# Kernel optimization log

Measured on AMD Instinct MI355X. Metric: run time of the kernel, lower is better.

Reference implementation:

```python
"""One inference step (prompt group + sample group, shared weights) of a gated-parallel hybrid decoder trunk.

Per layer (DEPTH layers, all weights carry a leading DEPTH axis):
  mod = silu(c) @ w_ada + b_ada -> (shift1, scale1, gate1, shift2, scale2, gate2), each (B, D_MODEL)
  Token-mixing sub-layer on h = RMSNorm(x)*(1+scale1)+shift1:
    z = h @ w_in   (single combined input projection, columns split as
        [conf_value D_CONF | conf_glu_gate D_CONF | rnn_x D_RNN | rnn_gate D_RNN | merge_gate_A D_MODEL | merge_gate_B D_MODEL])
    A: Conformer conv module: GLU -> causal depthwise conv (width 31) -> LayerNorm over channels -> swish -> w_conf_out
    B: Hawk RG-LRU: causal depthwise conv (width 4) -> block-diagonal gates r_t, i_t ->
       h_t = a_t*h_{t-1} + sqrt(1-a_t^2)*(i_t*x_t), a_t = sigmoid(L)^(8 r_t) -> * gelu(rnn_gate) -> w_rnn_out
    merged = sigmoid(merge_gate_A)*A + sigmoid(merge_gate_B)*B ; x += gate1 * (merged @ w_out)
  Channel-mixing sub-layer on h = RMSNorm(x)*(1+scale2)+shift2:
    u = h @ w_up (B,T,2*D_FF) -> causal depthwise conv (width 3) -> gelu(gate half) * value half -> w_down ; x += gate2 * ffn
Final RMSNorm.

Inputs:
  x_prompt (BATCH, SEQ, D_MODEL), x_sample (DEC_BATCH, DEC_SEQ, D_MODEL)
  state_conf_conv (DEPTH, DEC_BATCH, CONF_K-1, D_CONF)   last GLU-output rows fed to the width-31 conv
  state_rnn_conv  (DEPTH, DEC_BATCH, RNN_K-1, D_RNN)     last rnn_x rows fed to the width-4 conv
  state_rnn_h     (DEPTH, DEC_BATCH, D_RNN)              RG-LRU hidden state
  state_ffn_conv  (DEPTH, DEC_BATCH, FFN_K-1, 2*D_FF)    last up-projected rows fed to the width-3 conv
  c_prompt (BATCH, D_MODEL), c_sample (DEC_BATCH, D_MODEL), then weights.
Output tuple:
  (y_prompt (BATCH, SEQ, D_MODEL), y_sample (DEC_BATCH, DEC_SEQ, D_MODEL),
   new_conf_conv_prompt (DEPTH, BATCH, CONF_K-1, D_CONF), new_rnn_conv_prompt (DEPTH, BATCH, RNN_K-1, D_RNN),
   new_rnn_h_prompt (DEPTH, BATCH, D_RNN), new_ffn_conv_prompt (DEPTH, BATCH, FFN_K-1, 2*D_FF),
   new_conf_conv_sample (DEPTH, DEC_BATCH, CONF_K-1, D_CONF), new_rnn_conv_sample (DEPTH, DEC_BATCH, RNN_K-1, D_RNN),
   new_rnn_h_sample (DEPTH, DEC_BATCH, D_RNN), new_ffn_conv_sample (DEPTH, DEC_BATCH, FFN_K-1, 2*D_FF))
"""
import jax, jax.numpy as jnp
from jax import lax

D_MODEL = 1024
BATCH = 8
SEQ = 2048
DEPTH = 1
DEC_BATCH = 128
DEC_SEQ = 8

D_CONF = D_MODEL
CONF_K = 31
D_RNN = 5 * D_MODEL // 4
RNN_BLOCKS = 8
RNN_BLK = D_RNN // RNN_BLOCKS
RNN_K = 4
LRU_C = 8.0
D_FF = 3 * D_MODEL
FFN_K = 3
N_MOD = 6
EPS = 1e-6
IN_SPLITS = [D_CONF, 2 * D_CONF, 2 * D_CONF + D_RNN, 2 * D_CONF + 2 * D_RNN, 2 * D_CONF + 2 * D_RNN + D_MODEL]
D_IN = 2 * D_CONF + 2 * D_RNN + 2 * D_MODEL


def _rmsnorm(x, g):
    xf = x.astype(jnp.float32)
    y = xf * lax.rsqrt(jnp.mean(xf * xf, axis=-1, keepdims=True) + EPS) * g.astype(jnp.float32)
    return y.astype(x.dtype)


def _layernorm(x, g, b):
    xf = x.astype(jnp.float32)
    mu = jnp.mean(xf, axis=-1, keepdims=True)
    var = jnp.mean(jnp.square(xf - mu), axis=-1, keepdims=True)
    y = (xf - mu) * lax.rsqrt(var + EPS) * g.astype(jnp.float32) + b.astype(jnp.float32)
    return y.astype(x.dtype)


def _causal_dwconv(buf, u, w, b):
    """buf (B,K-1,C) past inputs, u (B,T,C), w (K,C), b (C,) -> (out (B,T,C), new buf (B,K-1,C))."""
    k = w.shape[0]
    t = u.shape[1]
    full = jnp.concatenate([buf.astype(u.dtype), u], axis=1)
    out = full[:, 0:t] * w[0]
    for j in range(1, k):
        out = out + full[:, j:j + t] * w[j]
    return out + b, full[:, t:]


def _linear_scan(a, bx, h0):
    """h_t = a_t * h_{t-1} + bx_t over positions. a, bx (B,T,C) f32; h0 (B,C) f32."""
    def step(h, ab):
        a_t, b_t = ab
        h = a_t * h + b_t
        return h, h
    h_last, hs = lax.scan(step, h0, (jnp.swapaxes(a, 0, 1), jnp.swapaxes(bx, 0, 1)))
    return jnp.swapaxes(hs, 0, 1), h_last


def _layer(x, c, conf_buf, rconv_buf, h0, ffn_buf, p):
    bsz, t, _ = x.shape
    mod = jax.nn.silu(c) @ p["w_ada"] + p["b_ada"]
    shift1, scale1, gate1, shift2, scale2, gate2 = [m[:, None, :] for m in jnp.split(mod, N_MOD, axis=-1)]

    h = _rmsnorm(x, p["g_norm1"]) * (1 + scale1) + shift1
    z = h @ p["w_in"]
    conf_v, conf_g, rnn_x, rnn_gate, mg_a, mg_b = jnp.split(z, IN_SPLITS, axis=-1)

    u = conf_v * jax.nn.sigmoid(conf_g)
    u, new_conf_buf = _causal_dwconv(conf_buf, u, p["w_conf_dw"], p["b_conf_dw"])
    u = jax.nn.silu(_layernorm(u, p["g_conf_ln"], p["b_conf_ln"]))
    y_a = u @ p["w_conf_out"]

    xr, new_rconv_buf = _causal_dwconv(rconv_buf, rnn_x, p["w_rnn_conv"], p["b_rnn_conv"])
    xb = xr.reshape(bsz, t, RNN_BLOCKS, RNN_BLK)
    r = jax.nn.sigmoid((jnp.einsum("btgi,gij->btgj", xb, p["w_rg"]).reshape(bsz, t, D_RNN) + p["b_rg"]).astype(jnp.float32))
    ig = jax.nn.sigmoid((jnp.einsum("btgi,gij->btgj", xb, p["w_ig"]).reshape(bsz, t, D_RNN) + p["b_ig"]).astype(jnp.float32))
    log_a = -LRU_C * r * jax.nn.softplus(-p["lru_lambda"].astype(jnp.float32))
    a = jnp.exp(log_a)
    mult = jnp.sqrt(-jnp.expm1(2.0 * log_a))
    bx = mult * ig * xr.astype(jnp.float32)
    hs, h_last = _linear_scan(a, bx, h0.astype(jnp.float32))
    y_b = (hs.astype(x.dtype) * jax.nn.gelu(rnn_gate)) @ p["w_rnn_out"]

    merged = jax.nn.sigmoid(mg_a) * y_a + jax.nn.sigmoid(mg_b) * y_b
    x = x + gate1 * (merged @ p["w_out"])

    h = _rmsnorm(x, p["g_norm2"]) * (1 + scale2) + shift2
    up = h @ p["w_up"]
    up, new_ffn_buf = _causal_dwconv(ffn_buf, up, p["w_ffn_dw"], p["b_ffn_dw"])
    g, v = jnp.split(up, 2, axis=-1)
    x = x + gate2 * ((jax.nn.gelu(g) * v) @ p["w_down"])
    return x, new_conf_buf, new_rconv_buf, h_last.astype(x.dtype), new_ffn_buf


def setup_inputs(seed: int = 0) -> dict:
    key = jax.random.key(seed)
    ks = jax.random.split(key, 40)
    f32 = jnp.float32
    nrm = lambda k, shape, scale: jax.random.normal(k, shape, f32) * scale
    L = DEPTH
    u_a = jax.random.uniform(ks[0], (L, D_RNN), f32, 0.9, 0.999)
    s = u_a ** (1.0 / LRU_C)
    lru_lambda = jnp.log(s / (1.0 - s))
    return {
        "x_prompt": nrm(ks[1], (BATCH, SEQ, D_MODEL), 1.0),
        "x_sample": nrm(ks[2], (DEC_BATCH, DEC_SEQ, D_MODEL), 1.0),
        "state_conf_conv": nrm(ks[3], (L, DEC_BATCH, CONF_K - 1, D_CONF), 0.5),
        "state_rnn_conv": nrm(ks[4], (L, DEC_BATCH, RNN_K - 1, D_RNN), 0.5),
        "state_rnn_h": nrm(ks[5], (L, DEC_BATCH, D_RNN), 0.5),
        "state_ffn_conv": nrm(ks[6], (L, DEC_BATCH, FFN_K - 1, 2 * D_FF), 0.5),
        "c_prompt": nrm(ks[7], (BATCH, D_MODEL), 1.0),
        "c_sample": nrm(ks[8], (DEC_BATCH, D_MODEL), 1.0),
        "w_ada": nrm(ks[9], (L, D_MODEL, N_MOD * D_MODEL), 0.5 * D_MODEL ** -0.5),
        "b_ada": nrm(ks[10], (L, N_MOD * D_MODEL), 0.02),
        "g_norm1": 1.0 + nrm(ks[11], (L, D_MODEL), 0.02),
        "w_in": nrm(ks[12], (L, D_MODEL, D_IN), D_MODEL ** -0.5),
        "w_conf_dw": nrm(ks[13], (L, CONF_K, D_CONF), CONF_K ** -0.5),
        "b_conf_dw": nrm(ks[14], (L, D_CONF), 0.02),
        "g_conf_ln": 1.0 + nrm(ks[15], (L, D_CONF), 0.02),
        "b_conf_ln": nrm(ks[16], (L, D_CONF), 0.02),
        "w_conf_out": nrm(ks[17], (L, D_CONF, D_MODEL), D_CONF ** -0.5),
        "w_rnn_conv": nrm(ks[18], (L, RNN_K, D_RNN), RNN_K ** -0.5),
        "b_rnn_conv": nrm(ks[19], (L, D_RNN), 0.02),
        "w_rg": nrm(ks[20], (L, RNN_BLOCKS, RNN_BLK, RNN_BLK), RNN_BLK ** -0.5),
        "b_rg": nrm(ks[21], (L, D_RNN), 0.02),
        "w_ig": nrm(ks[22], (L, RNN_BLOCKS, RNN_BLK, RNN_BLK), RNN_BLK ** -0.5),
        "b_ig": nrm(ks[23], (L, D_RNN), 0.02),
        "lru_lambda": lru_lambda,
        "w_rnn_out": nrm(ks[24], (L, D_RNN, D_MODEL), D_RNN ** -0.5),
        "w_out": nrm(ks[25], (L, D_MODEL, D_MODEL), D_MODEL ** -0.5),
        "g_norm2": 1.0 + nrm(ks[26], (L, D_MODEL), 0.02),
        "w_up": nrm(ks[27], (L, D_MODEL, 2 * D_FF), D_MODEL ** -0.5),
        "w_ffn_dw": nrm(ks[28], (L, FFN_K, 2 * D_FF), FFN_K ** -0.5),
        "b_ffn_dw": nrm(ks[29], (L, 2 * D_FF), 0.02),
        "w_down": nrm(ks[30], (L, D_FF, D_MODEL), D_FF ** -0.5),
        "g_final": 1.0 + nrm(ks[31], (D_MODEL,), 0.02),
    }


def reference(x_prompt, x_sample, state_conf_conv, state_rnn_conv, state_rnn_h, state_ffn_conv,
              c_prompt, c_sample, w_ada, b_ada, g_norm1, w_in, w_conf_dw, b_conf_dw, g_conf_ln,
              b_conf_ln, w_conf_out, w_rnn_conv, b_rnn_conv, w_rg, b_rg, w_ig, b_ig, lru_lambda,
              w_rnn_out, w_out, g_norm2, w_up, w_ffn_dw, b_ffn_dw, w_down, g_final):
    bp = x_prompt.shape[0]
    dt = x_prompt.dtype
    xp, xs = x_prompt, x_sample
    conf_p, rconv_p, h_p, ffn_p = [], [], [], []
    conf_s, rconv_s, h_s, ffn_s = [], [], [], []
    for l in range(DEPTH):
        p = {"w_ada": w_ada[l], "b_ada": b_ada[l], "g_norm1": g_norm1[l], "w_in": w_in[l],
             "w_conf_dw": w_conf_dw[l], "b_conf_dw": b_conf_dw[l], "g_conf_ln": g_conf_ln[l],
             "b_conf_ln": b_conf_ln[l], "w_conf_out": w_conf_out[l], "w_rnn_conv": w_rnn_conv[l],
             "b_rnn_conv": b_rnn_conv[l], "w_rg": w_rg[l], "b_rg": b_rg[l], "w_ig": w_ig[l],
             "b_ig": b_ig[l], "lru_lambda": lru_lambda[l], "w_rnn_out": w_rnn_out[l],
             "w_out": w_out[l], "g_norm2": g_norm2[l], "w_up": w_up[l], "w_ffn_dw": w_ffn_dw[l],
             "b_ffn_dw": b_ffn_dw[l], "w_down": w_down[l]}
        xp, cb, rb, hl, fb = _layer(
            xp, c_prompt,
            jnp.zeros((bp, CONF_K - 1, D_CONF), dt), jnp.zeros((bp, RNN_K - 1, D_RNN), dt),
            jnp.zeros((bp, D_RNN), dt), jnp.zeros((bp, FFN_K - 1, 2 * D_FF), dt), p)
        conf_p.append(cb); rconv_p.append(rb); h_p.append(hl); ffn_p.append(fb)
        xs, cb, rb, hl, fb = _layer(
            xs, c_sample, state_conf_conv[l], state_rnn_conv[l], state_rnn_h[l], state_ffn_conv[l], p)
        conf_s.append(cb); rconv_s.append(rb); h_s.append(hl); ffn_s.append(fb)
    y_prompt = _rmsnorm(xp, g_final)
    y_sample = _rmsnorm(xs, g_final)
    return (y_prompt, y_sample,
            jnp.stack(conf_p), jnp.stack(rconv_p), jnp.stack(h_p), jnp.stack(ffn_p),
            jnp.stack(conf_s), jnp.stack(rconv_s), jnp.stack(h_s), jnp.stack(ffn_s))
```

## Files before the change

kernel.hip:

```cpp
#include <hip/hip_runtime.h>
#include <hip/hip_cooperative_groups.h>
#include <cstdio>
namespace cg = cooperative_groups;

#define LAS __attribute__((address_space(3)))
typedef unsigned short bf16_t;
typedef short bf16x8 __attribute__((ext_vector_type(8)));
typedef float f32x4 __attribute__((ext_vector_type(4)));
typedef float f32x2 __attribute__((ext_vector_type(2)));
typedef unsigned u32x4 __attribute__((ext_vector_type(4)));
typedef unsigned u32x2 __attribute__((ext_vector_type(2)));

constexpr int MP = 16384, MS = 1024, MT = MP + MS;
constexpr int DM = 1024, DC = 1024, DR = 1280, DFF = 3072, DIN = 6656, NMOD = 6144, NBATCH = 136;
constexpr int SEQ = 2048, DSEQ = 8;
constexpr float EPS = 1e-6f;
constexpr int NTHREADS = 512, NWAVES = 8;
#ifndef REP_PHASE
#define REP_PHASE -1
#endif
#define REPS(k) ((REP_PHASE == (k)) ? 2 : 1)

constexpr size_t A1K = (size_t)MT * 1024 * 2, A1280 = (size_t)MT * 1280 * 2;
constexpr size_t WS_WIN = 0;
// ... 39 lines not shown
constexpr size_t O_FFN_S = O_H_S + (size_t)128 * 1280;
constexpr size_t O_END = O_FFN_S + (size_t)128 * 2 * 6144;

constexpr int LDS_STAGE = 131072, LDS_EXCH = 8192, LDS_CW = LDS_STAGE + LDS_EXCH, LDS_BARW = LDS_CW + 4096, LDS_BYTES = LDS_BARW + 16;

struct Params { const float* in[32]; float* out; unsigned char* ws; };

typedef __bf16 bf16x2_t __attribute__((ext_vector_type(2)));
__device__ __forceinline__ unsigned pk_bf16(float lo, float hi) { const f32x2 v = {lo, hi}; const bf16x2_t b = __builtin_convertvector(v, bf16x2_t); return __builtin_bit_cast(unsigned, b); }
__device__ __forceinline__ float bf_lo(unsigned w) { return __uint_as_float(w << 16); }
__device__ __forceinline__ float bf_hi(unsigned w) { return __uint_as_float(w & 0xffff0000u); }
__device__ __forceinline__ float sigmoidf_(float x) { return __builtin_amdgcn_rcpf(1.0f + __expf(-x)); }
__device__ __forceinline__ float siluf_(float x) { return x * sigmoidf_(x); }
__device__ __forceinline__ float gelu_tanh(float x) { const float u = 1.5957691216057308f * (x + 0.044715f * x * x * x); return x * sigmoidf_(u); }
__device__ __forceinline__ f32x2 sigmoid2(f32x2 x) { const f32x2 t = x * (-1.4426950408889634f); f32x2 e; e.x = __builtin_amdgcn_exp2f(t.x); e.y = __builtin_amdgcn_exp2f(t.y);
    const f32x2 d = e + 1.0f; f32x2 r; r.x = __builtin_amdgcn_rcpf(d.x); r.y = __builtin_amdgcn_rcpf(d.y); return r; }
__device__ __forceinline__ f32x2 gelu2(f32x2 x) {
    const f32x2 t = x * ((x * x) * (-0.10294324f) + (-2.3022082f)); f32x2 e; e.x = __builtin_amdgcn_exp2f(t.x); e.y = __builtin_amdgcn_exp2f(t.y);
    const f32x2 d = e + 1.0f; f32x2 r; r.x = __builtin_amdgcn_rcpf(d.x); r.y = __builtin_amdgcn_rcpf(d.y); return x * r; }
__device__ __forceinline__ float wave_sum(float v) {
#pragma unroll
    for (int o = 1; o < 64; o <<= 1) v += __shfl_xor(v, o);
    return v;
}
__device__ __forceinline__ int batch_of_row(int r) { return r < MP ? (r >> 11) : 8 + ((r - MP) >> 3); }
__device__ __forceinline__ int opaque_tid() { int t = threadIdx.x; asm volatile("" : "+v"(t)); return t; }
#define LDS_FENCE() asm volatile("s_waitcnt lgkmcnt(0)" ::: "memory")

namespace pg8 {
constexpr int BM = 256, BK = 64, HALF = 128, HTB = HALF * BK * 2, STAGE_BYTES = 8 * HTB, NXCD = 8, WGM = 8;
__host__ __device__ __forceinline__ int lds_byte(int r, int c) { const int st = (r >> 4) * 2 + (c >> 5), rr = r & 15, cc = c & 31, ob = rr * 64 + cc * 2; return st * 1024 + (ob ^ (((ob >> 9) & 1) << 5)); }
__host__ __device__ __forceinline__ void stage_rc(int b, int& R, int& C) { const int st = b / 1024, sb = b % 1024, swz = sb ^ (((sb >> 9) & 1) << 5); R = (st >> 1) * 16 + swz / 64; C = (st & 1) * 32 + (swz % 64) / 2; }
__host__ __device__ __forceinline__ int perm32(int rho) { const int n = rho >> 4, i = rho & 15; return 8 * (i >> 2) + 4 * n + (i & 3); }
struct Unit { int pm, pn; };
struct Gemm { const bf16_t* A; const bf16_t* Bt; int M, N, K; };
struct StaticOrder {
    int nM, nN, nwg, G, c;
    __device__ void init(int M, int N, int G_, int c_) { nM = M / BM; nN = N / BM; nwg = nM * nN; G = G_; c = c_; }
    __device__ bool next(int i, Unit& u) const {
        const long L = (long)i * G + c; if (L >= nwg) return false;
        int wgid = (int)L; { const int q = nwg / NXCD, r = nwg % NXCD, xcd = wgid % NXCD, off = wgid / NXCD; wgid = (xcd < r ? xcd * (q + 1) : r * (q + 1) + (xcd - r) * q) + off; }
        const int nig = WGM * nN, gid = wgid / nig, fm = gid * WGM, gsz = (nM - fm) < WGM ? (nM - fm) : WGM;
        u.pm = fm + ((wgid % nig) % gsz); u.pn = (wgid % nig) / gsz; return true;
    }
};

template <class Epi>
__device__ __forceinline__ void gemm_phase(LAS unsigned char* lds, const Gemm g, const StaticOrder& S, const Epi& E) {
    int tid_ = threadIdx.x; asm volatile("" : "+v"(tid_));
    const int tid = tid_, wid = __builtin_amdgcn_readfirstlane(tid >> 6), lane = tid & 63, wr = wid >> 2, wc = wid & 3, fr = lane & 15, fq = lane >> 4;
    const int K = g.K, nt = K / BK;
    unsigned voffA[2], voffB[2];
#pragma unroll
    for (int i = 0; i < 2; ++i) { int R, C; stage_rc(tid * 16 + i * 8192, R, C); const int Rb = Epi::PERM ? ((R & ~31) + perm32(R & 31)) : R;
        voffA[i] = (unsigned)(R * K + C) * 2u; voffB[i] = (unsigned)(Rb * K + C) * 2u; }
    const size_t kstep = (size_t)(BK * 2);
    const size_t hstep = (size_t)HALF * K * 2;
    const size_t tstep = 2 * hstep;
    const unsigned ldsw = (unsigned)wid * 1024u;
    const int aoff = lds_byte(wr * 64 + fr, fq * 8), boff = lds_byte(wc * 32 + fr, fq * 8);
#define PG8_SA(b, h) (((b) * 2 + (h)) * HTB)
#define PG8_SB(b, h) ((4 + (b) * 2 + (h)) * HTB)
#define PG8_STAGE(bufoff, gbase, voff) do { _Pragma("unroll") for (int _i = 0; _i < 2; ++_i) \
        __builtin_amdgcn_global_load_lds((const unsigned*)((const char*)(gbase) + (voff)[_i]), (LAS unsigned*)(lds + (bufoff) + ldsw + _i * 8192), 16, 0, 0); } while (0)
#define PG8_LDA(dst, b, h) do { _Pragma("unroll") for (int m = 0; m < 4; ++m) _Pragma("unroll") for (int k = 0; k < 2; ++k) dst[m][k] = *(const LAS bf16x8*)(lds + PG8_SA(b, h) + aoff + m * 2048 + k * 1024); } while (0)
#define PG8_LDB(dst, b, h) do { _Pragma("unroll") for (int n = 0; n < 2; ++n) _Pragma("unroll") for (int k = 0; k < 2; ++k) dst[n][k] = *(const LAS bf16x8*)(lds + PG8_SB(b, h) + boff + n * 2048 + k * 1024); } while (0)
#define PG8_MMA(ai, bj, At, Bt) do { __builtin_amdgcn_s_setprio(1); _Pragma("unroll") for (int m = 0; m < 4; ++m) _Pragma("unroll") for (int n = 0; n < 2; ++n) _Pragma("unroll") for (int k = 0; k < 2; ++k) \
        acc[ai][bj][m][n] = __builtin_amdgcn_mfma_f32_16x16x32_bf16(Bt[n][k], At[m][k], acc[ai][bj][m][n], 0, 0, 0); __builtin_amdgcn_s_setprio(0); } while (0)
#define PG8_WAIT_V(n) asm volatile("s_waitcnt vmcnt(" #n ")" ::: "memory")
#define PG8_WAIT_L(n) asm volatile("s_waitcnt lgkmcnt(" #n ")" ::: "memory")
#define PG8_BAR __builtin_amdgcn_s_barrier()
#define PG8_SCHED __builtin_amdgcn_sched_barrier(0)
    Unit cur, nxt; int ui = 0;
    if (!S.next(0, cur)) return;
    f32x4 acc[2][2][4][2];
#pragma unroll
    for (int a = 0; a < 2; ++a)
#pragma unroll
        for (int b = 0; b < 2; ++b)
#pragma unroll
            for (int m = 0; m < 4; ++m)
#pragma unroll
                for (int n = 0; n < 2; ++n) acc[a][b][m][n] = (f32x4){0.f, 0.f, 0.f, 0.f};
    bf16x8 At[4][2], B0[2][2], B1[2][2];
    const char* cA = (const char*)g.A + (size_t)cur.pm * tstep; const char* cB = (const char*)g.Bt + (size_t)cur.pn * tstep;
    PG8_STAGE(PG8_SB(0, 0), cB, voffB); PG8_STAGE(PG8_SA(0, 0), cA, voffA); PG8_STAGE(PG8_SB(0, 1), cB + hstep, voffB); PG8_STAGE(PG8_SA(0, 1), cA + hstep, voffA);
    if (wr == 1) PG8_BAR;
    PG8_WAIT_V(4); PG8_BAR;
    PG8_STAGE(PG8_SB(1, 0), cB + kstep, voffB); PG8_STAGE(PG8_SA(1, 0), cA + kstep, voffA); PG8_STAGE(PG8_SB(1, 1), cB + hstep + kstep, voffB);
    PG8_WAIT_V(6); PG8_BAR;
    for (;;) {
        const bool has_next = S.next(ui + 1, nxt);
        const char* nA = has_next ? (const char*)g.A + (size_t)nxt.pm * tstep : cA; const char* nB = has_next ? (const char*)g.Bt + (size_t)nxt.pn * tstep : cB;
        for (int t = 0; t < nt; t += 2) {
            const bool last = (t == nt - 2);
            const char* a1 = cA + (size_t)(t + 1) * kstep;
            const char* a2 = last ? nA : cA + (size_t)(t + 2) * kstep; const char* b2 = last ? nB : cB + (size_t)(t + 2) * kstep;
            const char* a3 = a2 + kstep; const char* b3 = b2 + kstep;
            PG8_LDB(B0, 0, 0); PG8_SCHED; PG8_LDA(At, 0, 0); PG8_STAGE(PG8_SA(1, 1), a1 + hstep, voffA);
            PG8_WAIT_L(8); PG8_BAR; PG8_WAIT_L(0); PG8_MMA(0, 0, At, B0); PG8_BAR; PG8_SCHED;
            PG8_LDB(B1, 0, 1); PG8_STAGE(PG8_SB(0, 0), b2, voffB);
            PG8_BAR; PG8_WAIT_L(0); PG8_MMA(0, 1, At, B1); PG8_BAR;
            PG8_LDA(At, 0, 1); PG8_STAGE(PG8_SA(0, 0), a2, voffA);
            PG8_BAR; PG8_WAIT_L(0); PG8_MMA(1, 0, At, B0); PG8_BAR; PG8_SCHED;
            PG8_STAGE(PG8_SB(0, 1), b2 + hstep, voffB);
            PG8_WAIT_V(6); PG8_BAR; PG8_MMA(1, 1, At, B1); PG8_BAR;
            PG8_LDB(B0, 1, 0); PG8_SCHED; PG8_LDA(At, 1, 0); PG8_STAGE(PG8_SA(0, 1), a2 + hstep, voffA);
            PG8_WAIT_L(8); PG8_BAR; PG8_WAIT_L(0); PG8_MMA(0, 0, At, B0); PG8_BAR; PG8_SCHED;
            PG8_LDB(B1, 1, 1); PG8_STAGE(PG8_SB(1, 0), b3, voffB);
            PG8_BAR; PG8_WAIT_L(0); PG8_MMA(0, 1, At, B1); PG8_BAR;
            PG8_LDA(At, 1, 1); PG8_STAGE(PG8_SA(1, 0), a3, voffA);
            PG8_BAR; PG8_WAIT_L(0); PG8_MMA(1, 0, At, B0); PG8_BAR; PG8_SCHED;
            PG8_STAGE(PG8_SB(1, 1), b3 + hstep, voffB);
            PG8_WAIT_V(6); PG8_BAR; PG8_MMA(1, 1, At, B1); PG8_BAR;
        }
        { int e_fr = fr, e_fq = fq, e_wr = wr, e_wc = wc; asm volatile("" : "+v"(e_fr), "+v"(e_fq), "+s"(e_wr), "+s"(e_wc));
          E(acc, cur, e_wr, e_wc, e_fr, e_fq); }
        if (!has_next) break;
#pragma unroll
        for (int a = 0; a < 2; ++a)
#pragma unroll
            for (int b = 0; b < 2; ++b)
#pragma unroll
                for (int m = 0; m < 4; ++m)
#pragma unroll
                    for (int n = 0; n < 2; ++n) acc[a][b][m][n] = (f32x4){0.f, 0.f, 0.f, 0.f};
        cur = nxt; cA = nA; cB = nB; ++ui;
    }
    PG8_WAIT_V(0);
    if (wr == 0) PG8_BAR;
    PG8_BAR;
#undef PG8_SA
#undef PG8_SB
#undef PG8_STAGE
#undef PG8_LDA
#undef PG8_LDB
#undef PG8_MMA
#undef PG8_WAIT_V
#undef PG8_WAIT_L
#undef PG8_SCHED
}
}
using pg8::Unit;

typedef const f32x4 (&AccRef)[2][2][4][2];

struct EpiIn {
    static constexpr bool PERM = true;
    bf16_t *uglu, *rnnx, *gg, *sga, *sgb; float* out;
    __device__ __forceinline__ void operator()(AccRef acc, const Unit& u, int wr, int wc, int fr, int fq) const {
        const int row0 = u.pm * 256 + wr * 64 + fr, cl = wc * 32 + 8 * fq;
        if (u.pn < 8) {
            const int col = u.pn * 128 + cl;
#pragma unroll
            for (int ai = 0; ai < 2; ++ai)
#pragma unroll
                for (int m = 0; m < 4; ++m) {
                    const int r = row0 + ai * 128 + m * 16;
                    f32x4 o[2];
#pragma unroll
                    for (int n = 0; n < 2; ++n)
#pragma unroll
                        for (int jp = 0; jp < 2; ++jp) { const f32x2 vv = {acc[ai][0][m][n][2 * jp], acc[ai][0][m][n][2 * jp + 1]}, gg2 = {acc[ai][1][m][n][2 * jp], acc[ai][1][m][n][2 * jp + 1]};
                            const f32x2 r = vv * sigmoid2(gg2); o[n][2 * jp] = r.x; o[n][2 * jp + 1] = r.y; }
                    u32x4 w; w.x = pk_bf16(o[0][0], o[0][1]); w.y = pk_bf16(o[0][2], o[0][3]); w.z = pk_bf16(o[1][0], o[1][1]); w.w = pk_bf16(o[1][2], o[1][3]);
                    *(u32x4*)(uglu + (size_t)r * 1024 + col) = w;
                    float* so = nullptr;
                    if (r < MP) { const int t = r & 2047; if (t >= 2018) so = out + O_CONF_P + ((size_t)(r >> 11) * 30 + (t - 2018)) * 1024 + col; }
                    else { const int s = r - MP; so = out + O_CONF_S + ((size_t)(s >> 3) * 30 + 22 + (s & 7)) * 1024 + col; }
                    if (so) { *(f32x4*)so = o[0]; *(f32x4*)(so + 4) = o[1]; }
                }
        } else if (u.pn < 13) {
#pragma unroll
            for (int ai = 0; ai < 2; ++ai)
#pragma unroll
                for (int m = 0; m < 4; ++m) {
                    const int r = row0 + ai * 128 + m * 16;
                    float* so = nullptr;
                    if (r < MP) { const int t = r & 2047; if (t >= 2045) so = out + O_RCONV_P + ((size_t)(r >> 11) * 3 + (t - 2045)) * 1280; }
                    else { const int s = r - MP; if ((s & 7) >= 5) so = out + O_RCONV_S + ((size_t)(s >> 3) * 3 + (s & 7) - 5) * 1280; }
#pragma unroll
                    for (int bj = 0; bj < 2; ++bj) {
                        const int col = (u.pn - 8) * 256 + bj * 128 + cl;
                        const f32x4 v0 = acc[ai][bj][m][0], v1 = acc[ai][bj][m][1];
                        u32x4 w; w.x = pk_bf16(v0[0], v0[1]); w.y = pk_bf16(v0[2], v0[3]); w.z = pk_bf16(v1[0], v1[1]); w.w = pk_bf16(v1[2], v1[3]);
                        *(u32x4*)(rnnx + (size_t)r * 1280 + col) = w;
                        if (so) { *(f32x4*)(so + col) = v0; *(f32x4*)(so + col + 4) = v1; }
                    }
                }
        } else if (u.pn < 18) { act_store<true>(acc, gg, 1280, (u.pn - 13) * 256 + cl, row0); }
        else if (u.pn < 22) { act_store<false>(acc, sga, 1024, (u.pn - 18) * 256 + cl, row0); }
        else { act_store<false>(acc, sgb, 1024, (u.pn - 22) * 256 + cl, row0); }
    }
    template <bool ISG> __device__ __forceinline__ void act_store(AccRef acc, bf16_t* dst, int ld, int c0, int row0) const {
#pragma unroll
        for (int ai = 0; ai < 2; ++ai)
#pragma unroll
            for (int m = 0; m < 4; ++m) {
                const int r = row0 + ai * 128 + m * 16;
#pragma unroll
                for (int bj = 0; bj < 2; ++bj) {
                    f32x4 v0 = acc[ai][bj][m][0], v1 = acc[ai][bj][m][1];
#pragma unroll
                    for (int jp = 0; jp < 2; ++jp) { const f32x2 a = {v0[2 * jp], v0[2 * jp + 1]}, b = {v1[2 * jp], v1[2 * jp + 1]};
                        const f32x2 ra = ISG ? gelu2(a) : sigmoid2(a), rb = ISG ? gelu2(b) : sigmoid2(b);
                        v0[2 * jp] = ra.x; v0[2 * jp + 1] = ra.y; v1[2 * jp] = rb.x; v1[2 * jp + 1] = rb.y; }
                    u32x4 w; w.x = pk_bf16(v0[0], v0[1]); w.y = pk_bf16(v0[2], v0[3]); w.z = pk_bf16(v1[0], v1[1]); w.w = pk_bf16(v1[2], v1[3]);
                    *(u32x4*)(dst + (size_t)r * ld + c0 + bj * 128) = w;
                }
            }
    }
};

template <int MODE> struct EpiMerge {
    static constexpr bool PERM = true;
    bf16_t* T; const bf16_t* gate;
    __device__ __forceinline__ void operator()(AccRef acc, const Unit& u, int wr, int wc, int fr, int fq) const {
        const int row0 = u.pm * 256 + wr * 64 + fr, col0 = u.pn * 256 + wc * 32 + 8 * fq;
#pragma unroll
        for (int ai = 0; ai < 2; ++ai)
#pragma unroll
            for (int m = 0; m < 4; ++m) {
                const size_t rb = (size_t)(row0 + ai * 128 + m * 16) * 1024;
#pragma unroll
                for (int bj = 0; bj < 2; ++bj) {
                    const size_t off = rb + col0 + bj * 128;
                    const u32x4 gw = *(const u32x4*)(gate + off);
                    const f32x4 v0 = acc[ai][bj][m][0], v1 = acc[ai][bj][m][1];
                    float o[8];
                    o[0] = v0[0] * bf_lo(gw.x); o[1] = v0[1] * bf_hi(gw.x); o[2] = v0[2] * bf_lo(gw.y); o[3] = v0[3] * bf_hi(gw.y);
                    o[4] = v1[0] * bf_lo(gw.z); o[5] = v1[1] * bf_hi(gw.z); o[6] = v1[2] * bf_lo(gw.w); o[7] = v1[3] * bf_hi(gw.w);
                    if (MODE == 1) { const u32x4 tw = *(const u32x4*)(T + off);
                        o[0] += bf_lo(tw.x); o[1] += bf_hi(tw.x); o[2] += bf_lo(tw.y); o[3] += bf_hi(tw.y); o[4] += bf_lo(tw.z); o[5] += bf_hi(tw.z); o[6] += bf_lo(tw.w); o[7] += bf_hi(tw.w); }
                    u32x4 w; w.x = pk_bf16(o[0], o[1]); w.y = pk_bf16(o[2], o[3]); w.z = pk_bf16(o[4], o[5]); w.w = pk_bf16(o[6], o[7]);
                    *(u32x4*)(T + off) = w;
                }
            }
    }
};

template <bool INPLACE> struct EpiRes {
    static constexpr bool PERM = true;
    const float* xp; bf16_t* xb; const float* mod; int goff;
    __device__ __forceinline__ void operator()(AccRef acc, const Unit& u, int wr, int wc, int fr, int fq) const {
        const int row0 = u.pm * 256 + wr * 64 + fr, col0 = u.pn * 256 + wc * 32 + 8 * fq;
#pragma unroll
        for (int ai = 0; ai < 2; ++ai)
#pragma unroll
            for (int m = 0; m < 4; ++m) {
                const int r = row0 + ai * 128 + m * 16;
                const float* gp = mod + (size_t)(r >> 11) * NMOD + goff;
#pragma unroll
                for (int bj = 0; bj < 2; ++bj) {
                    const int c = col0 + bj * 128;
                    const f32x4 g0 = *(const f32x4*)(gp + c), g1 = *(const f32x4*)(gp + c + 4);
                    f32x4 x0, x1;
                    if (!INPLACE) { x0 = *(const f32x4*)(xp + (size_t)r * 1024 + c); x1 = *(const f32x4*)(xp + (size_t)r * 1024 + c + 4); }
                    else { const u32x4 w = *(const u32x4*)(xb + (size_t)r * 1024 + c); x0 = (f32x4){bf_lo(w.x), bf_hi(w.x), bf_lo(w.y), bf_hi(w.y)}; x1 = (f32x4){bf_lo(w.z), bf_hi(w.z), bf_lo(w.w), bf_hi(w.w)}; }
                    x0 = x0 + g0 * acc[ai][bj][m][0]; x1 = x1 + g1 * acc[ai][bj][m][1];
                    u32x4 o; o.x = pk_bf16(x0[0], x0[1]); o.y = pk_bf16(x0[2], x0[3]); o.z = pk_bf16(x1[0], x1[1]); o.w = pk_bf16(x1[2], x1[3]);
                    *(u32x4*)(xb + (size_t)r * 1024 + c) = o;
                }
            }
    }
};

struct EpiUp {
    static constexpr bool PERM = true;
    bf16_t* act; const float* wdw; const float* bdw; float* ups; float* upa; float* upb; float* out; LAS unsigned char* exch;
    template <int CTRL> static __device__ __forceinline__ float dpp_keep(float old, float src) {
        return __builtin_bit_cast(float, __builtin_amdgcn_update_dpp(__builtin_bit_cast(int, old), __builtin_bit_cast(int, src), CTRL, 0xf, 0xf, false)); }
    __device__ __forceinline__ void conv_prompt(AccRef acc, const Unit& u, int wr, int wc, int fr, int fq) const {
        const int cl = wc * 32 + 8 * fq;
#pragma unroll
        for (int ai = 0; ai < 2; ++ai) {
            const int slab = 2 * ai + wr;
            const int rowb = u.pm * 256 + ai * 128 + wr * 64 + fr;
#pragma unroll
            for (int n = 0; n < 2; ++n)
#pragma unroll
            for (int jp = 0; jp < 2; ++jp) {
                float gq[4][2];
                int clx = cl;
#pragma unroll
                for (int bj = 0; bj < 2; ++bj) {
                    asm volatile("" : "+v"(clx));
                    const int col = bj * 3072 + u.pn * 128 + clx + 4 * n + 2 * jp;
                    const LAS float* cwp = (const LAS float*)(exch + LDS_EXCH) + bj * 128 + clx + 4 * n + 2 * jp;
                    const f32x2 W0 = *(const LAS f32x2*)cwp, W1 = *(const LAS f32x2*)(cwp + 256), W2 = *(const LAS f32x2*)(cwp + 512), BB = *(const LAS f32x2*)(cwp + 768);
                    f32x2 X1 = {0.f, 0.f}, X2 = {0.f, 0.f};
                    if (slab > 0) {
                        X1 = *(const LAS f32x2*)(exch + (size_t)(((((slab - 1) * 2 + 1) * 2 + bj) * 128 + clx + 4 * n + 2 * jp) * 4));
                        X2 = *(const LAS f32x2*)(exch + (size_t)(((((slab - 1) * 2 + 0) * 2 + bj) * 128 + clx + 4 * n + 2 * jp) * 4));
                    }
#pragma unroll
                    for (int jj = 0; jj < 2; ++jj) {
#pragma unroll
                        for (int m = 0; m < 4; ++m) {
                            const float cur = acc[ai][bj][m][n][2 * jp + jj];
                            float t1, t2;
                            if (m == 0) { t1 = X1[jj]; t2 = (fr == 0) ? X2[jj] : X1[jj]; }
                            else { const float prv = acc[ai][bj][m > 0 ? m - 1 : 0][n][2 * jp + jj]; t1 = dpp_keep<0x10F>(0.f, prv); t2 = dpp_keep<0x10E>(0.f, prv); }
                            const float p1 = dpp_keep<0x111>(t1, cur);
                            const float p2 = dpp_keep<0x112>(t2, cur);
                            const float cv = W2[jj] * cur + W1[jj] * p1 + W0[jj] * p2 + BB[jj];
                            if (bj == 0) gq[m][jj] = gelu_tanh(cv); else gq[m][jj] *= cv;
                        }
// ... 23 lines not shown
            __builtin_amdgcn_s_barrier(); __builtin_amdgcn_s_barrier();
            return;
        }
        f32x2 cwv; LAS f32x2* cwd;
        {
            const int t = (wr * 4 + wc) * 64 + fq * 16 + fr;
            const int k = t >> 7, rem = (t & 127) * 2, bj = rem >> 7, c2 = rem & 127;
            const float* srcp = (k < 3 ? wdw + (size_t)k * 6144 : bdw) + bj * 3072 + u.pn * 128 + c2;
            cwv = *(const f32x2*)srcp; cwd = (LAS f32x2*)((LAS float*)(exch + LDS_EXCH) + k * 256 + bj * 128 + c2);
        }
        if (fr >= 14) {
#pragma unroll
            for (int ai = 0; ai < 2; ++ai)
#pragma unroll
                for (int bj = 0; bj < 2; ++bj)
#pragma unroll
                    for (int n = 0; n < 2; ++n)
                        *(LAS f32x4*)(exch + (size_t)(((((2 * ai + wr) * 2 + (fr - 14)) * 2 + bj) * 128 + cl + 4 * n) * 4)) = acc[ai][bj][3][n];
        }
        if (wr == 0 && fr < 2) {
#pragma unroll
            for (int bj = 0; bj < 2; ++bj)
#pragma unroll
                for (int n = 0; n < 2; ++n) *(f32x4*)(upa + ((size_t)(u.pm * 2 + fr)) * 6144 + bj * 3072 + u.pn * 128 + cl + 4 * n) = acc[0][bj][0][n];
        }
        if (wr == 1 && fr >= 14) {
#pragma unroll
            for (int bj = 0; bj < 2; ++bj)
#pragma unroll
                for (int n = 0; n < 2; ++n) {
                    *(f32x4*)(upb + ((size_t)(u.pm * 2 + fr - 14)) * 6144 + bj * 3072 + u.pn * 128 + cl + 4 * n) = acc[1][bj][3][n];
                    if ((u.pm & 7) == 7) *(f32x4*)(out + O_FFN_P + ((size_t)((u.pm >> 3) * 2 + fr - 14)) * 6144 + bj * 3072 + u.pn * 128 + cl + 4 * n) = acc[1][bj][3][n];
                }
        }
        *cwd = cwv;
        asm volatile("s_waitcnt lgkmcnt(0)" ::: "memory");
        __builtin_amdgcn_s_barrier(); __builtin_amdgcn_s_barrier();
        asm volatile("" ::: "memory");
        conv_prompt(acc, u, wr, wc, fr, fq);
    }
};

__device__ __forceinline__ void transpose_item(const float* W, int K, int N, bf16_t* WT, int k0, int n0, int nd0, LAS float* scr, int lane) {
#pragma unroll 8
    for (int i = 0; i < 32; ++i) { const int kk = 2 * i + (lane >> 5); scr[kk * 33 + (lane & 31)] = W[(size_t)(k0 + kk) * N + n0 + (lane & 31)]; }
    LDS_FENCE();
    const int c = lane & 7;
#pragma unroll
    for (int j = 0; j < 4; ++j) { const int n = (lane >> 3) + 8 * j; const LAS float* s = scr + (8 * c) * 33 + n;
        u32x4 o; o.x = pk_bf16(s[0 * 33], s[1 * 33]); o.y = pk_bf16(s[2 * 33], s[3 * 33]); o.z = pk_bf16(s[4 * 33], s[5 * 33]); o.w = pk_bf16(s[6 * 33], s[7 * 33]);
        *(u32x4*)(WT + (size_t)(nd0 + n) * K + k0 + 8 * c) = o; }
    LDS_FENCE();
}
__device__ __forceinline__ int perm_in(int n) { if (n >= 2048) return n; const int bj = n >> 10, rem = n & 1023; return 256 * (rem >> 7) + 128 * bj + (rem & 127); }
__device__ __forceinline__ int perm_up(int n) { const int bj = n >= 3072 ? 1 : 0, rem = n - bj * 3072; return 256 * (rem >> 7) + 128 * bj + (rem & 127); }

__device__ __forceinline__ void split8(const float (&v)[8], bf16x8& hi, bf16x8& lo) {
    unsigned h[4], l[4];
#pragma unroll
    for (int i = 0; i < 4; ++i) { h[i] = pk_bf16(v[2 * i], v[2 * i + 1]); l[i] = pk_bf16(v[2 * i] - bf_lo(h[i]), v[2 * i + 1] - bf_hi(h[i])); }
    u32x4 H = {h[0], h[1], h[2], h[3]}, L = {l[0], l[1], l[2], l[3]};
    hi = __builtin_bit_cast(bf16x8, H); lo = __builtin_bit_cast(bf16x8, L);
}

constexpr int TI0 = (1024 / 64) * (DIN / 32), TI1 = TI0 + (1024 / 64) * (1024 / 32), TI2 = TI1 + (1280 / 64) * (1024 / 32), TI3 = TI2 + (1024 / 64) * (1024 / 32),
              TI4 = TI3 + (1024 / 64) * (6144 / 32), TI5 = TI4 + (3072 / 64) * (1024 / 32);
__device__ __forceinline__ void weight_transposes(const Params& P, LAS unsigned char* lds, int lo, int hi, int rot) {
    const int tid = opaque_tid(), lane = tid & 63, wave = tid >> 6;
    unsigned char* ws = P.ws;
    LAS float* scr = (LAS float*)(lds + wave * 8448);
    const int G = gridDim.x, gw = ((blockIdx.x + rot) % G) * NWAVES + wave, NGW = G * NWAVES;
    for (int it = lo + gw; it < hi; it += NGW) {
        const float* W; int K, N, loc, pm; bf16_t* WT;
        if (it < TI0) { W = P.in[11]; K = 1024; N = DIN; WT = (bf16_t*)(ws + WS_WIN); loc = it; pm = 1; }
        else if (it < TI1) { W = P.in[16]; K = 1024; N = 1024; WT = (bf16_t*)(ws + WS_WCA); loc = it - TI0; pm = 0; }
        else if (it < TI2) { W = P.in[24]; K = 1280; N = 1024; WT = (bf16_t*)(ws + WS_WRB); loc = it - TI1; pm = 0; }
        else if (it < TI3) { W = P.in[25]; K = 1024; N = 1024; WT = (bf16_t*)(ws + WS_WO); loc = it - TI2; pm = 0; }
        else if (it < TI4) { W = P.in[27]; K = 1024; N = 6144; WT = (bf16_t*)(ws + WS_WUP); loc = it - TI3; pm = 2; }
        else { W = P.in[30]; K = 3072; N = 1024; WT = (bf16_t*)(ws + WS_WDN); loc = it - TI4; pm = 0; }
        const int nblk = N / 32, kb = loc / nblk, nb = loc % nblk, n0 = nb * 32;
        const int nd0 = pm == 1 ? perm_in(n0) : (pm == 2 ? perm_up(n0) : n0);
        transpose_item(W, K, N, WT, kb * 64, n0, nd0, scr, lane);
    }
}

__device__ __forceinline__ void phase0(const Params& P, LAS unsigned char* lds) {
    const int tid = opaque_tid(), lane = tid & 63, wave = tid >> 6, G = gridDim.x, bid = blockIdx.x;
    unsigned char* ws = P.ws;
    weight_transposes(P, lds, 0, TI0, 0);
    {
        const int gt = bid * NTHREADS + tid, NT = G * NTHREADS;
        bf16_t* wrg = (bf16_t*)(ws + WS_WRG); bf16_t* wig = (bf16_t*)(ws + WS_WIG);
        for (int e = gt; e < 8 * 160 * 160; e += NT) { const int g = e / 25600, rem = e % 25600, j = rem / 160, i = rem % 160;
            const size_t src = (size_t)g * 25600 + (size_t)i * 160 + j;
            wrg[e] = (bf16_t)(pk_bf16(P.in[19][src], 0.f) & 0xffffu); wig[e] = (bf16_t)(pk_bf16(P.in[21][src], 0.f) & 0xffffu); }
        for (int e = gt; e < 1280; e += NT) ((float*)(ws + WS_SP8))[e] = 8.0f * log1pf(expf(-P.in[23][e]));
        for (int e = gt; e < 144 * 128; e += NT) { const int row = e >> 7, k8 = (e & 127) * 8;
            float av[8];
#pragma unroll
            for (int i = 0; i < 8; ++i) av[i] = 0.f;
            if (row < NBATCH) { const float* cp = (row < 8) ? P.in[6] + (size_t)row * 1024 : P.in[7] + (size_t)(row - 8) * 1024;
                const f32x4 c0 = *(const f32x4*)(cp + k8), c1 = *(const f32x4*)(cp + k8 + 4);
#pragma unroll
                for (int i = 0; i < 4; ++i) { av[i] = siluf_(c0[i]); av[4 + i] = siluf_(c1[i]); } }
            bf16x8 hi, lo; split8(av, hi, lo);
            *(bf16x8*)((bf16_t*)(ws + WS_SCH) + (size_t)row * 1024 + k8) = hi; *(bf16x8*)((bf16_t*)(ws + WS_SCL) + (size_t)row * 1024 + k8) = lo; }
        const f32x4* st = (const f32x4*)P.in[2]; f32x4* dst = (f32x4*)(P.out + O_CONF_S);
        for (int e = gt; e < 128 * 22 * 256; e += NT) { const int b = e / (22 * 256), rem = e % (22 * 256), i = rem / 256, c4 = rem % 256;
            dst[((size_t)b * 30 + i) * 256 + c4] = st[((size_t)b * 30 + i + 8) * 256 + c4]; }
    }
}
__device__ __forceinline__ void phase0_mod(const Params& P, LAS unsigned char* lds) {
    const int tid = opaque_tid(), lane = tid & 63, wave = tid >> 6, G = gridDim.x, bid = blockIdx.x;
    unsigned char* ws = P.ws;
    {
        const int fr = lane & 15, fq = lane >> 4;
        LAS float* red = (LAS float*)lds;
        const float* wada = P.in[8]; const float* bada = P.in[9];
        const bf16_t* sch = (const bf16_t*)(ws + WS_SCH); const bf16_t* scl = (const bf16_t*)(ws + WS_SCL);
        float* mod = (float*)(ws + WS_MOD);
        for (int task = bid; task < NMOD / 32; task += G) {
            const int n0 = task * 32, kbase = wave * 128;
            f32x4 acc[2][9];
#pragma unroll
            for (int t = 0; t < 2; ++t)
#pragma unroll
                for (int i = 0; i < 9; ++i) acc[t][i] = (f32x4){0.f, 0.f, 0.f, 0.f};
#pragma unroll 1
            for (int ks = 0; ks < 4; ++ks) {
                const int k0 = kbase + ks * 32 + fq * 8;
                float bv0[8], bv1[8];
#pragma unroll
                for (int i = 0; i < 8; ++i) { bv0[i] = wada[(size_t)(k0 + i) * NMOD + n0 + fr]; bv1[i] = wada[(size_t)(k0 + i) * NMOD + n0 + 16 + fr]; }
                bf16x8 ah[9], al[9];
#pragma unroll
                for (int rt = 0; rt < 9; ++rt) { ah[rt] = *(const bf16x8*)(sch + (size_t)(rt * 16 + fr) * 1024 + k0); al[rt] = *(const bf16x8*)(scl + (size_t)(rt * 16 + fr) * 1024 + k0); }
                bf16x8 bh0, bl0, bh1, bl1; split8(bv0, bh0, bl0); split8(bv1, bh1, bl1);
#pragma unroll
                for (int rt = 0; rt < 9; ++rt) {
                    acc[0][rt] = __builtin_amdgcn_mfma_f32_16x16x32_bf16(ah[rt], bh0, acc[0][rt], 0, 0, 0);
                    acc[0][rt] = __builtin_amdgcn_mfma_f32_16x16x32_bf16(al[rt], bh0, acc[0][rt], 0, 0, 0);
                    acc[0][rt] = __builtin_amdgcn_mfma_f32_16x16x32_bf16(ah[rt], bl0, acc[0][rt], 0, 0, 0);
                    acc[1][rt] = __builtin_amdgcn_mfma_f32_16x16x32_bf16(ah[rt], bh1, acc[1][rt], 0, 0, 0);
                    acc[1][rt] = __builtin_amdgcn_mfma_f32_16x16x32_bf16(al[rt], bh1, acc[1][rt], 0, 0, 0);
                    acc[1][rt] = __builtin_amdgcn_mfma_f32_16x16x32_bf16(ah[rt], bl1, acc[1][rt], 0, 0, 0);
                }
            }
#pragma unroll
            for (int t = 0; t < 2; ++t) {
#pragma unroll
                for (int rt = 0; rt < 9; ++rt)
#pragma unroll
                    for (int j = 0; j < 4; ++j) red[(wave * 144 + rt * 16 + fq * 4 + j) * 16 + fr] = acc[t][rt][j];
                __syncthreads();
                for (int idx = tid; idx < NBATCH * 16; idx += NTHREADS) { const int row = idx >> 4, col = idx & 15;
                    float s = bada[n0 + t * 16 + col];
#pragma unroll
                    for (int w = 0; w < 8; ++w) s += red[(w * 144 + row) * 16 + col];
                    mod[(size_t)row * NMOD + n0 + t * 16 + col] = s; }
                __syncthreads();
            }
        }
    }
    weight_transposes(P, lds, TI0, TI5, 64);
}

template <int MODE>
__device__ __forceinline__ void phase_norm(const float* xp, const float* xs, const bf16_t* xb, const float* g, const float* mod, int shift_off, int scale_off, bf16_t* dst, float* ydst) {
    const int tid = opaque_tid(), lane = tid & 63, wave = tid >> 6;
    const int gw = blockIdx.x * NWAVES + wave, NGW = gridDim.x * NWAVES;
    for (int row0 = gw; row0 < MT; row0 += 2 * NGW) {
        f32x4 v[2][4], gv[4], sc[2][4], sh[2][4];
        int rows[2]; rows[0] = row0; rows[1] = (row0 + NGW < MT) ? row0 + NGW : row0;
#pragma unroll
        for (int j = 0; j < 4; ++j) gv[j] = *(const f32x4*)(g + 4 * lane + 256 * j);
#pragma unroll
        for (int t = 0; t < 2; ++t) {
            const int row = rows[t];
            if (MODE == 0) { const float* xr = (row < MP) ? xp + (size_t)row * 1024 : xs + (size_t)(row - MP) * 1024;
#pragma unroll
                for (int j = 0; j < 4; ++j) v[t][j] = *(const f32x4*)(xr + 4 * lane + 256 * j); }
            else {
#pragma unroll
                for (int j = 0; j < 4; ++j) { const u32x2 w = *(const u32x2*)(xb + (size_t)row * 1024 + 4 * lane + 256 * j); v[t][j] = (f32x4){bf_lo(w.x), bf_hi(w.x), bf_lo(w.y), bf_hi(w.y)}; } }
            if (MODE != 2) { const float* mp = mod + (size_t)batch_of_row(row) * NMOD;
#pragma unroll
                for (int j = 0; j < 4; ++j) { sc[t][j] = *(const f32x4*)(mp + scale_off + 4 * lane + 256 * j); sh[t][j] = *(const f32x4*)(mp + shift_off + 4 * lane + 256 * j); } }
        }
#pragma unroll
        for (int t = 0; t < 2; ++t) {
            const int row = rows[t];
            float ss = 0.f;
#pragma unroll
            for (int j = 0; j < 4; ++j) ss += v[t][j][0] * v[t][j][0] + v[t][j][1] * v[t][j][1] + v[t][j][2] * v[t][j][2] + v[t][j][3] * v[t][j][3];
            const float rstd = rsqrtf(wave_sum(ss) * (1.0f / 1024.0f) + EPS);
#pragma unroll
            for (int j = 0; j < 4; ++j) {
                const int c = 4 * lane + 256 * j;
                if (MODE == 2) { *(f32x4*)(ydst + (size_t)row * 1024 + c) = v[t][j] * rstd * gv[j]; }
                else {
                    f32x4 o;
#pragma unroll
                    for (int i = 0; i < 4; ++i) o[i] = v[t][j][i] * rstd * gv[j][i] * (1.0f + sc[t][j][i]) + sh[t][j][i];
                    u32x2 w; w.x = pk_bf16(o[0], o[1]); w.y = pk_bf16(o[2], o[3]);
                    *(u32x2*)(dst + (size_t)row * 1024 + c) = w;
                }
            }
        }
    }
}

constexpr int RB_RAW = 0, RB_XRB = 21504, RB_SA = 43008, RB_SB = 84992, RB_CAR = 126976;
__device__ __forceinline__ float neg_expm1(float x) {
    const float p = -x * (1.0f + x * (0.5f + x * (0.16666667f + x * (0.041666668f + x * (0.008333334f + x * 0.0013888889f)))));
    return (x > -0.25f) ? p : 1.0f - __expf(x);
}
struct RgPre { u32x4 v[3]; float cst; };
// ... 545 lines not shown
```

Before: 1.131 ms.

## Interleave permuted weight columns at 32-wide granularity and transpose all weights upfront

After: 1.106 ms. 1.02x faster.

```diff
diff --git a/kernel.hip b/kernel.hip
--- a/kernel.hip
+++ b/kernel.hip
@@ -115,11 +115,12 @@
     const int K = g.K, nt = K / BK;
     unsigned voffA[2], voffB[2];
 #pragma unroll
-    for (int i = 0; i < 2; ++i) { int R, C; stage_rc(tid * 16 + i * 8192, R, C); const int Rb = Epi::PERM ? ((R & ~31) + perm32(R & 31)) : R;
+    for (int i = 0; i < 2; ++i) { int R, C; stage_rc(tid * 16 + i * 8192, R, C); const int Rb = Epi::PERM ? ((R >> 5) * 64 + perm32(R & 31)) : R;
         voffA[i] = (unsigned)(R * K + C) * 2u; voffB[i] = (unsigned)(Rb * K + C) * 2u; }
     const size_t kstep = (size_t)(BK * 2);
     const size_t hstep = (size_t)HALF * K * 2;
     const size_t tstep = 2 * hstep;
+    const size_t hstepB = Epi::PERM ? (size_t)32 * K * 2 : hstep;
     const unsigned ldsw = (unsigned)wid * 1024u;
     const int aoff = lds_byte(wr * 64 + fr, fq * 8), boff = lds_byte(wc * 32 + fr, fq * 8);
 #define PG8_SA(b, h) (((b) * 2 + (h)) * HTB)
@@ -147,10 +148,10 @@
                 for (int n = 0; n < 2; ++n) acc[a][b][m][n] = (f32x4){0.f, 0.f, 0.f, 0.f};
     bf16x8 At[4][2], B0[2][2], B1[2][2];
     const char* cA = (const char*)g.A + (size_t)cur.pm * tstep; const char* cB = (const char*)g.Bt + (size_t)cur.pn * tstep;
-    PG8_STAGE(PG8_SB(0, 0), cB, voffB); PG8_STAGE(PG8_SA(0, 0), cA, voffA); PG8_STAGE(PG8_SB(0, 1), cB + hstep, voffB); PG8_STAGE(PG8_SA(0, 1), cA + hstep, voffA);
+    PG8_STAGE(PG8_SB(0, 0), cB, voffB); PG8_STAGE(PG8_SA(0, 0), cA, voffA); PG8_STAGE(PG8_SB(0, 1), cB + hstepB, voffB); PG8_STAGE(PG8_SA(0, 1), cA + hstep, voffA);
     if (wr == 1) PG8_BAR;
     PG8_WAIT_V(4); PG8_BAR;
-    PG8_STAGE(PG8_SB(1, 0), cB + kstep, voffB); PG8_STAGE(PG8_SA(1, 0), cA + kstep, voffA); PG8_STAGE(PG8_SB(1, 1), cB + hstep + kstep, voffB);
+    PG8_STAGE(PG8_SB(1, 0), cB + kstep, voffB); PG8_STAGE(PG8_SA(1, 0), cA + kstep, voffA); PG8_STAGE(PG8_SB(1, 1), cB + hstepB + kstep, voffB);
     PG8_WAIT_V(6); PG8_BAR;
     for (;;) {
         const bool has_next = S.next(ui + 1, nxt);
@@ -166,7 +167,7 @@
             PG8_BAR; PG8_WAIT_L(0); PG8_MMA(0, 1, At, B1); PG8_BAR;
             PG8_LDA(At, 0, 1); PG8_STAGE(PG8_SA(0, 0), a2, voffA);
             PG8_BAR; PG8_WAIT_L(0); PG8_MMA(1, 0, At, B0); PG8_BAR; PG8_SCHED;
-            PG8_STAGE(PG8_SB(0, 1), b2 + hstep, voffB);
+            PG8_STAGE(PG8_SB(0, 1), b2 + hstepB, voffB);
             PG8_WAIT_V(6); PG8_BAR; PG8_MMA(1, 1, At, B1); PG8_BAR;
             PG8_LDB(B0, 1, 0); PG8_SCHED; PG8_LDA(At, 1, 0); PG8_STAGE(PG8_SA(0, 1), a2 + hstep, voffA);
             PG8_WAIT_L(8); PG8_BAR; PG8_WAIT_L(0); PG8_MMA(0, 0, At, B0); PG8_BAR; PG8_SCHED;
@@ -174,7 +175,7 @@
             PG8_BAR; PG8_WAIT_L(0); PG8_MMA(0, 1, At, B1); PG8_BAR;
             PG8_LDA(At, 1, 1); PG8_STAGE(PG8_SA(1, 0), a3, voffA);
             PG8_BAR; PG8_WAIT_L(0); PG8_MMA(1, 0, At, B0); PG8_BAR; PG8_SCHED;
-            PG8_STAGE(PG8_SB(1, 1), b3 + hstep, voffB);
+            PG8_STAGE(PG8_SB(1, 1), b3 + hstepB, voffB);
             PG8_WAIT_V(6); PG8_BAR; PG8_MMA(1, 1, At, B1); PG8_BAR;
         }
         { int e_fr = fr, e_fq = fq, e_wr = wr, e_wc = wc; asm volatile("" : "+v"(e_fr), "+v"(e_fq), "+s"(e_wr), "+s"(e_wc));
@@ -244,16 +245,16 @@
                     else { const int s = r - MP; if ((s & 7) >= 5) so = out + O_RCONV_S + ((size_t)(s >> 3) * 3 + (s & 7) - 5) * 1280; }
 #pragma unroll
                     for (int bj = 0; bj < 2; ++bj) {
-                        const int col = (u.pn - 8) * 256 + bj * 128 + cl;
+                        const int col = (u.pn - 8) * 256 + wc * 64 + bj * 32 + 8 * fq;
                         const f32x4 v0 = acc[ai][bj][m][0], v1 = acc[ai][bj][m][1];
                         u32x4 w; w.x = pk_bf16(v0[0], v0[1]); w.y = pk_bf16(v0[2], v0[3]); w.z = pk_bf16(v1[0], v1[1]); w.w = pk_bf16(v1[2], v1[3]);
                         *(u32x4*)(rnnx + (size_t)r * 1280 + col) = w;
                         if (so) { *(f32x4*)(so + col) = v0; *(f32x4*)(so + col + 4) = v1; }
                     }
                 }
-        } else if (u.pn < 18) { act_store<true>(acc, gg, 1280, (u.pn - 13) * 256 + cl, row0); }
-        else if (u.pn < 22) { act_store<false>(acc, sga, 1024, (u.pn - 18) * 256 + cl, row0); }
-        else { act_store<false>(acc, sgb, 1024, (u.pn - 22) * 256 + cl, row0); }
+        } else if (u.pn < 18) { act_store<true>(acc, gg, 1280, (u.pn - 13) * 256 + wc * 64 + 8 * fq, row0); }
+        else if (u.pn < 22) { act_store<false>(acc, sga, 1024, (u.pn - 18) * 256 + wc * 64 + 8 * fq, row0); }
+        else { act_store<false>(acc, sgb, 1024, (u.pn - 22) * 256 + wc * 64 + 8 * fq, row0); }
     }
     template <bool ISG> __device__ __forceinline__ void act_store(AccRef acc, bf16_t* dst, int ld, int c0, int row0) const {
 #pragma unroll
@@ -269,7 +270,7 @@
                         const f32x2 ra = ISG ? gelu2(a) : sigmoid2(a), rb = ISG ? gelu2(b) : sigmoid2(b);
                         v0[2 * jp] = ra.x; v0[2 * jp + 1] = ra.y; v1[2 * jp] = rb.x; v1[2 * jp + 1] = rb.y; }
                     u32x4 w; w.x = pk_bf16(v0[0], v0[1]); w.y = pk_bf16(v0[2], v0[3]); w.z = pk_bf16(v1[0], v1[1]); w.w = pk_bf16(v1[2], v1[3]);
-                    *(u32x4*)(dst + (size_t)r * ld + c0 + bj * 128) = w;
+                    *(u32x4*)(dst + (size_t)r * ld + c0 + bj * 32) = w;
                 }
             }
     }
@@ -279,7 +280,7 @@
     static constexpr bool PERM = true;
     bf16_t* T; const bf16_t* gate;
     __device__ __forceinline__ void operator()(AccRef acc, const Unit& u, int wr, int wc, int fr, int fq) const {
-        const int row0 = u.pm * 256 + wr * 64 + fr, col0 = u.pn * 256 + wc * 32 + 8 * fq;
+        const int row0 = u.pm * 256 + wr * 64 + fr, col0 = u.pn * 256 + wc * 64 + 8 * fq;
 #pragma unroll
         for (int ai = 0; ai < 2; ++ai)
 #pragma unroll
@@ -287,7 +288,7 @@
                 const size_t rb = (size_t)(row0 + ai * 128 + m * 16) * 1024;
 #pragma unroll
                 for (int bj = 0; bj < 2; ++bj) {
-                    const size_t off = rb + col0 + bj * 128;
+                    const size_t off = rb + col0 + bj * 32;
                     const u32x4 gw = *(const u32x4*)(gate + off);
                     const f32x4 v0 = acc[ai][bj][m][0], v1 = acc[ai][bj][m][1];
                     float o[8];
@@ -306,7 +307,7 @@
     static constexpr bool PERM = true;
     const float* xp; bf16_t* xb; const float* mod; int goff;
     __device__ __forceinline__ void operator()(AccRef acc, const Unit& u, int wr, int wc, int fr, int fq) const {
-        const int row0 = u.pm * 256 + wr * 64 + fr, col0 = u.pn * 256 + wc * 32 + 8 * fq;
+        const int row0 = u.pm * 256 + wr * 64 + fr, col0 = u.pn * 256 + wc * 64 + 8 * fq;
 #pragma unroll
         for (int ai = 0; ai < 2; ++ai)
 #pragma unroll
@@ -315,7 +316,7 @@
                 const float* gp = mod + (size_t)(r >> 11) * NMOD + goff;
 #pragma unroll
                 for (int bj = 0; bj < 2; ++bj) {
-                    const int c = col0 + bj * 128;
+                    const int c = col0 + bj * 32;
                     const f32x4 g0 = *(const f32x4*)(gp + c), g1 = *(const f32x4*)(gp + c + 4);
                     f32x4 x0, x1;
                     if (!INPLACE) { x0 = *(const f32x4*)(xp + (size_t)r * 1024 + c); x1 = *(const f32x4*)(xp + (size_t)r * 1024 + c + 4); }
@@ -445,8 +446,8 @@
         *(u32x4*)(WT + (size_t)(nd0 + n) * K + k0 + 8 * c) = o; }
     LDS_FENCE();
 }
-__device__ __forceinline__ int perm_in(int n) { if (n >= 2048) return n; const int bj = n >> 10, rem = n & 1023; return 256 * (rem >> 7) + 128 * bj + (rem & 127); }
-__device__ __forceinline__ int perm_up(int n) { const int bj = n >= 3072 ? 1 : 0, rem = n - bj * 3072; return 256 * (rem >> 7) + 128 * bj + (rem & 127); }
+__device__ __forceinline__ int perm_in(int n) { if (n >= 2048) return n; const int bj = n >> 10, rem = n & 1023, c = rem & 127; return 256 * (rem >> 7) + (c >> 5) * 64 + bj * 32 + (c & 31); }
+__device__ __forceinline__ int perm_up(int n) { const int bj = n >= 3072 ? 1 : 0, rem = n - bj * 3072, c = rem & 127; return 256 * (rem >> 7) + (c >> 5) * 64 + bj * 32 + (c & 31); }
 
 __device__ __forceinline__ void split8(const float (&v)[8], bf16x8& hi, bf16x8& lo) {
     unsigned h[4], l[4];
@@ -456,31 +457,27 @@
     hi = __builtin_bit_cast(bf16x8, H); lo = __builtin_bit_cast(bf16x8, L);
 }
 
-constexpr int TI0 = (1024 / 64) * (DIN / 32), TI1 = TI0 + (1024 / 64) * (1024 / 32), TI2 = TI1 + (1280 / 64) * (1024 / 32), TI3 = TI2 + (1024 / 64) * (1024 / 32),
-              TI4 = TI3 + (1024 / 64) * (6144 / 32), TI5 = TI4 + (3072 / 64) * (1024 / 32);
-__device__ __forceinline__ void weight_transposes(const Params& P, LAS unsigned char* lds, int lo, int hi, int rot) {
-    const int tid = opaque_tid(), lane = tid & 63, wave = tid >> 6;
-    unsigned char* ws = P.ws;
-    LAS float* scr = (LAS float*)(lds + wave * 8448);
-    const int G = gridDim.x, gw = ((blockIdx.x + rot) % G) * NWAVES + wave, NGW = G * NWAVES;
-    for (int it = lo + gw; it < hi; it += NGW) {
-        const float* W; int K, N, loc, pm; bf16_t* WT;
-        if (it < TI0) { W = P.in[11]; K = 1024; N = DIN; WT = (bf16_t*)(ws + WS_WIN); loc = it; pm = 1; }
-        else if (it < TI1) { W = P.in[16]; K = 1024; N = 1024; WT = (bf16_t*)(ws + WS_WCA); loc = it - TI0; pm = 0; }
-        else if (it < TI2) { W = P.in[24]; K = 1280; N = 1024; WT = (bf16_t*)(ws + WS_WRB); loc = it - TI1; pm = 0; }
-        else if (it < TI3) { W = P.in[25]; K = 1024; N = 1024; WT = (bf16_t*)(ws + WS_WO); loc = it - TI2; pm = 0; }
-        else if (it < TI4) { W = P.in[27]; K = 1024; N = 6144; WT = (bf16_t*)(ws + WS_WUP); loc = it - TI3; pm = 2; }
-        else { W = P.in[30]; K = 3072; N = 1024; WT = (bf16_t*)(ws + WS_WDN); loc = it - TI4; pm = 0; }
-        const int nblk = N / 32, kb = loc / nblk, nb = loc % nblk, n0 = nb * 32;
-        const int nd0 = pm == 1 ? perm_in(n0) : (pm == 2 ? perm_up(n0) : n0);
-        transpose_item(W, K, N, WT, kb * 64, n0, nd0, scr, lane);
-    }
-}
-
 __device__ __forceinline__ void phase0(const Params& P, LAS unsigned char* lds) {
     const int tid = opaque_tid(), lane = tid & 63, wave = tid >> 6, G = gridDim.x, bid = blockIdx.x;
     unsigned char* ws = P.ws;
-    weight_transposes(P, lds, 0, TI0, 0);
+    {
+        LAS float* scr = (LAS float*)(lds + wave * 8448);
+        const int gw = bid * NWAVES + wave, NGW = G * NWAVES;
+        constexpr int I0 = (1024 / 64) * (DIN / 32), I1 = I0 + (1024 / 64) * (1024 / 32), I2 = I1 + (1280 / 64) * (1024 / 32), I3 = I2 + (1024 / 64) * (1024 / 32),
+                      I4 = I3 + (1024 / 64) * (6144 / 32), I5 = I4 + (3072 / 64) * (1024 / 32);
+        for (int it = gw; it < I5; it += NGW) {
+            const float* W; int K, N, loc, pm; bf16_t* WT;
+            if (it < I0) { W = P.in[11]; K = 1024; N = DIN; WT = (bf16_t*)(ws + WS_WIN); loc = it; pm = 1; }
+            else if (it < I1) { W = P.in[16]; K = 1024; N = 1024; WT = (bf16_t*)(ws + WS_WCA); loc = it - I0; pm = 0; }
+            else if (it < I2) { W = P.in[24]; K = 1280; N = 1024; WT = (bf16_t*)(ws + WS_WRB); loc = it - I1; pm = 0; }
+            else if (it < I3) { W = P.in[25]; K = 1024; N = 1024; WT = (bf16_t*)(ws + WS_WO); loc = it - I2; pm = 0; }
+            else if (it < I4) { W = P.in[27]; K = 1024; N = 6144; WT = (bf16_t*)(ws + WS_WUP); loc = it - I3; pm = 2; }
+            else { W = P.in[30]; K = 3072; N = 1024; WT = (bf16_t*)(ws + WS_WDN); loc = it - I4; pm = 0; }
+            const int nblk = N / 32, kb = loc / nblk, nb = loc % nblk, n0 = nb * 32;
+            const int nd0 = pm == 1 ? perm_in(n0) : (pm == 2 ? perm_up(n0) : n0);
+            transpose_item(W, K, N, WT, kb * 64, n0, nd0, scr, lane);
+        }
+    }
     {
         const int gt = bid * NTHREADS + tid, NT = G * NTHREADS;
         bf16_t* wrg = (bf16_t*)(ws + WS_WRG); bf16_t* wig = (bf16_t*)(ws + WS_WIG);
@@ -555,7 +552,6 @@
             }
         }
     }
-    weight_transposes(P, lds, TI0, TI5, 64);
 }
 
 template <int MODE>
```
